# Kernel optimization log

Measured on AMD Instinct MI355X. Metric: run time of the kernel, lower is better.

The kernel has to match this reference:

```python
"""Interleaved hybrid streaming-encoder trunk, DEPTH post-norm (DeepNorm) layers.

Layer i uses token mixer (i mod 3): 0 = chunked gated linear attention (GLA),
1 = multi-head latent attention (MLA, DeepSeek-V3 style) with a decoupled rotary key,
2 = short gated depthwise convolution (LFM2 style). Each token mixer is followed by
a dense squared-ReLU MLP, and then by a sigmoid-gated per-layer input embedding.
All token mixing is chunk-causal with chunks of CHUNK frames.

Inputs:  x (BATCH, SEQ, D_MODEL) f32, p (DEPTH, BATCH, SEQ, 256) f32,
         positions (BATCH, SEQ) int32 absolute frame indices, plus weights.
Output:  (BATCH, SEQ, D_MODEL).
"""
import jax, jax.numpy as jnp
from jax import lax

D_MODEL = 1024
BATCH = 8
SEQ = 2048
DEPTH = 4

CHUNK = 64
N_MIXERS = 3
N_GLA = (DEPTH + 2) // 3
N_MLA = (DEPTH + 1) // 3
N_CONV = DEPTH // 3
ALPHA = (2 * DEPTH) ** 0.25
BETA = (8 * DEPTH) ** -0.25
LN_EPS = 1e-5
RMS_EPS = 1e-6
PLE_DIM = 256
D_FF = 4 * D_MODEL
MAX_OFFSET = 4096

GLA_HEADS = 4
GLA_DK = D_MODEL // 2 // GLA_HEADS
GLA_DV = D_MODEL // GLA_HEADS
GLA_GATE_RANK = 16
GLA_TAU = 16.0
GLA_HK = GLA_HEADS * GLA_DK
GLA_HV = GLA_HEADS * GLA_DV
GLA_SPLITS = [GLA_HK, 2 * GLA_HK, 2 * GLA_HK + GLA_HV, 2 * GLA_HK + GLA_HV + D_MODEL]
GLA_IN = 2 * GLA_HK + GLA_HV + D_MODEL + GLA_GATE_RANK

MLA_HEADS = 8
MLA_NOPE = 128
MLA_ROPE = 64
MLA_V = 128
MLA_Q_RANK = 256
MLA_KV_RANK = 256
MLA_IN = MLA_Q_RANK + MLA_KV_RANK + MLA_ROPE
ROPE_BASE = 10000.0
Q_BLOCK = 128

CONV_WIDTH = 3


def layer_norm(x, g, b):
    xf = x.astype(jnp.float32)
    mu = jnp.mean(xf, -1, keepdims=True)
    var = jnp.mean(jnp.square(xf - mu), -1, keepdims=True)
    return ((xf - mu) * lax.rsqrt(var + LN_EPS) * g + b).astype(x.dtype)


def rms_norm(x, g):
    xf = x.astype(jnp.float32)
    return (xf * lax.rsqrt(jnp.mean(xf * xf, -1, keepdims=True) + RMS_EPS) * g).astype(x.dtype)


def rope(x, cos, sin):
    x1, x2 = jnp.split(x, 2, axis=-1)
    return jnp.concatenate([x1 * cos - x2 * sin, x2 * cos + x1 * sin], axis=-1)


def gla_mixer(x, w_in, w_gate_up, b_gate, norm_g, w_out):
    B_, S_, _ = x.shape
    nc = S_ // CHUNK
    q, k, v, r, g_lr = jnp.split(x @ w_in, GLA_SPLITS, axis=-1)
    log_a = jax.nn.log_sigmoid((g_lr @ w_gate_up + b_gate).astype(jnp.float32)) / GLA_TAU

    def to_chunks(t, d):
        return t.astype(jnp.float32).reshape(B_, nc, CHUNK, GLA_HEADS, d).transpose(1, 0, 3, 2, 4)

    qc = to_chunks(q, GLA_DK) * GLA_DK ** -0.5
    kc = to_chunks(k, GLA_DK)
    vc = to_chunks(v, GLA_DV)
    lc = to_chunks(log_a, GLA_DK)

    def step(state, inp):
        q_, k_, v_, la = inp
        L = jnp.cumsum(la, axis=2)
        decay = jnp.exp(-jnp.abs(L[:, :, :, None, :] - L[:, :, None, :, :]))
        scores = jnp.einsum('bhtd,bhsd,bhtsd->bhts', q_, k_, decay)
        o = scores @ v_ + (q_ * jnp.exp(L)) @ state
        L_end = L[:, :, -1:, :]
        state = (jnp.exp(L_end[:, :, 0, :, None]) * state
                 + jnp.einsum('bhsd,bhse->bhde', k_ * jnp.exp(L_end - L), v_))
        return state, o

    s0 = jnp.zeros((B_, GLA_HEADS, GLA_DK, GLA_DV), jnp.float32)
    _, o = lax.scan(step, s0, (qc, kc, vc, lc))
    o = o.transpose(1, 0, 3, 2, 4).reshape(B_, S_, GLA_HEADS, GLA_DV)
    o = rms_norm(o, norm_g).reshape(B_, S_, GLA_HV) * jax.nn.silu(r.astype(jnp.float32))
    return o.astype(x.dtype) @ w_out


def mla_mixer(x, cos, sin, w_in, q_norm, kv_norm, w_uq, w_ukv, w_out):
    B_, S_, _ = x.shape
    c_q, c_kv, k_rope = jnp.split(x @ w_in, [MLA_Q_RANK, MLA_Q_RANK + MLA_KV_RANK], axis=-1)
    q = (rms_norm(c_q, q_norm) @ w_uq).reshape(B_, S_, MLA_HEADS, MLA_NOPE + MLA_ROPE)
    kv = (rms_norm(c_kv, kv_norm) @ w_ukv).reshape(B_, S_, MLA_HEADS, MLA_NOPE + MLA_V)
    q_nope, q_rope = jnp.split(q, [MLA_NOPE], axis=-1)
    k_nope, v = jnp.split(kv, [MLA_NOPE], axis=-1)
    q_rope = rope(q_rope, cos[:, :, None, :], sin[:, :, None, :])
    k_rope = rope(k_rope, cos, sin)
    qf = jnp.concatenate([q_nope.astype(jnp.float32), q_rope.astype(jnp.float32)], axis=-1)
    qf = qf * (MLA_NOPE + MLA_ROPE) ** -0.5
    kf = jnp.concatenate([k_nope.astype(jnp.float32),
                          jnp.broadcast_to(k_rope.astype(jnp.float32)[:, :, None, :],
                                           (B_, S_, MLA_HEADS, MLA_ROPE))], axis=-1)
    n_qb = S_ // Q_BLOCK
    q_blocks = qf.reshape(B_, n_qb, Q_BLOCK, MLA_HEADS, MLA_NOPE + MLA_ROPE).transpose(1, 0, 2, 3, 4)
    key_chunk = jnp.arange(S_) // CHUNK

    def attend(args):
        qb, bi = args
        q_chunk = (bi * Q_BLOCK + jnp.arange(Q_BLOCK)) // CHUNK
        s = jnp.einsum('bqhd,bkhd->bhqk', qb, kf)
        s = jnp.where(key_chunk[None, :] <= q_chunk[:, None], s, -jnp.inf)
        pr = jax.nn.softmax(s, axis=-1)
        return jnp.einsum('bhqk,bkhd->bqhd', pr.astype(v.dtype), v)

    o = lax.map(attend, (q_blocks, jnp.arange(n_qb)))
    o = o.transpose(1, 0, 2, 3, 4).reshape(B_, S_, MLA_HEADS * MLA_V)
    return o.astype(x.dtype) @ w_out


def conv_mixer(x, w_in, conv_w, w_out):
    b, c, u = jnp.split(x @ w_in, 3, axis=-1)
    z = lax.conv_general_dilated(c * u, conv_w[:, None, :], window_strides=(1,),
                                 padding=[(CONV_WIDTH - 1, 0)],
                                 dimension_numbers=('NWC', 'WIO', 'NWC'),
                                 feature_group_count=D_MODEL)
    return (b * z) @ w_out


def sq_relu_mlp(x, w1, w2):
    return jnp.square(jax.nn.relu(x @ w1)) @ w2


def setup_inputs(seed: int = 0) -> dict:
    key = jax.random.key(seed)
    ks = jax.random.split(key, 24)

    def nrm(i, shape, scale):
        return jax.random.normal(ks[i], shape, jnp.float32) * scale

    x = nrm(0, (BATCH, SEQ, D_MODEL), 1.0)
    p = nrm(1, (DEPTH, BATCH, SEQ, PLE_DIM), 1.0)
    offsets = jax.random.randint(ks[2], (BATCH, 1), 0, MAX_OFFSET, dtype=jnp.int32)
    positions = (offsets + jnp.arange(SEQ, dtype=jnp.int32)[None, :]).astype(jnp.int32)
    return {
        'x': x,
        'p': p,
        'positions': positions,
        'gla_w_in': nrm(3, (N_GLA, D_MODEL, GLA_IN), D_MODEL ** -0.5),
        'gla_w_gate_up': nrm(4, (N_GLA, GLA_GATE_RANK, GLA_HK), GLA_GATE_RANK ** -0.5),
        'gla_b_gate': nrm(5, (N_GLA, GLA_HK), 0.1),
        'gla_norm_g': 1.0 + nrm(6, (N_GLA, GLA_DV), 0.01),
        'gla_w_out': nrm(7, (N_GLA, GLA_HV, D_MODEL), GLA_HV ** -0.5 * BETA),
        'mla_w_in': nrm(8, (N_MLA, D_MODEL, MLA_IN), D_MODEL ** -0.5),
        'mla_q_norm': 1.0 + nrm(9, (N_MLA, MLA_Q_RANK), 0.01),
        'mla_kv_norm': 1.0 + nrm(10, (N_MLA, MLA_KV_RANK), 0.01),
        'mla_w_uq': nrm(11, (N_MLA, MLA_Q_RANK, MLA_HEADS * (MLA_NOPE + MLA_ROPE)), MLA_Q_RANK ** -0.5),
        'mla_w_ukv': nrm(12, (N_MLA, MLA_KV_RANK, MLA_HEADS * (MLA_NOPE + MLA_V)), MLA_KV_RANK ** -0.5),
        'mla_w_out': nrm(13, (N_MLA, MLA_HEADS * MLA_V, D_MODEL), (MLA_HEADS * MLA_V) ** -0.5 * BETA),
        'conv_w_in': nrm(14, (N_CONV, D_MODEL, 3 * D_MODEL), D_MODEL ** -0.5),
        'conv_w': nrm(15, (N_CONV, CONV_WIDTH, D_MODEL), CONV_WIDTH ** -0.5),
        'conv_w_out': nrm(16, (N_CONV, D_MODEL, D_MODEL), D_MODEL ** -0.5 * BETA),
        'ln_g': 1.0 + nrm(17, (DEPTH, 2, D_MODEL), 0.01),
        'ln_b': nrm(18, (DEPTH, 2, D_MODEL), 0.01),
        'mlp_w1': nrm(19, (DEPTH, D_MODEL, D_FF), D_MODEL ** -0.5),
        'mlp_w2': nrm(20, (DEPTH, D_FF, D_MODEL), D_FF ** -0.5 * BETA),
        'ple_w_gate': nrm(21, (DEPTH, D_MODEL, D_MODEL), D_MODEL ** -0.5),
        'ple_w_proj': nrm(22, (DEPTH, PLE_DIM, D_MODEL), PLE_DIM ** -0.5),
    }


def reference(x, p, positions, gla_w_in, gla_w_gate_up, gla_b_gate, gla_norm_g, gla_w_out,
              mla_w_in, mla_q_norm, mla_kv_norm, mla_w_uq, mla_w_ukv, mla_w_out,
              conv_w_in, conv_w, conv_w_out, ln_g, ln_b, mlp_w1, mlp_w2,
              ple_w_gate, ple_w_proj):
    inv_freq = ROPE_BASE ** (-jnp.arange(0, MLA_ROPE // 2, dtype=jnp.float32) * (2.0 / MLA_ROPE))
    ang = positions.astype(jnp.float32)[..., None] * inv_freq
    cos, sin = jnp.cos(ang), jnp.sin(ang)
    for i in range(DEPTH):
        j = i // N_MIXERS
        kind = i % N_MIXERS
        if kind == 0:
            h = gla_mixer(x, gla_w_in[j], gla_w_gate_up[j], gla_b_gate[j], gla_norm_g[j], gla_w_out[j])
        elif kind == 1:
            h = mla_mixer(x, cos, sin, mla_w_in[j], mla_q_norm[j], mla_kv_norm[j],
                          mla_w_uq[j], mla_w_ukv[j], mla_w_out[j])
        else:
            h = conv_mixer(x, conv_w_in[j], conv_w[j], conv_w_out[j])
        x = layer_norm(ALPHA * x + h, ln_g[i, 0], ln_b[i, 0])
        x = layer_norm(ALPHA * x + sq_relu_mlp(x, mlp_w1[i], mlp_w2[i]), ln_g[i, 1], ln_b[i, 1])
        x = x + jax.nn.sigmoid(x @ ple_w_gate[i]) * (p[i] @ ple_w_proj[i])
    return x
```

## Files before the change

kernel.hip:

```cpp
#include <hip/hip_runtime.h>
#include <hip/hip_cooperative_groups.h>
#include <cstdint>
#include <cstdio>
namespace cg = cooperative_groups;

constexpr int NB = 8, S = 2048, D = 1024, M = NB * S, DEPTH = 4, CH = 64, NCH = S / CH;
constexpr int FF = 4096, PLE = 256;
constexpr int GLA_IN = 3088, GH = 4, GDK = 128, GDV = 256, GHK = 512, GHV = 1024, GRANK = 16;
constexpr int MLA_IN = 576, MLA_INP = 768, MH = 8, MNOPE = 128, MROPE = 64, MV = 128, MQK = 192;
constexpr float ALPHA = 1.6817928305074290860622509524664f;
constexpr float LN_EPS = 1e-5f, RMS_EPS = 1e-6f;

#define LAS __attribute__((address_space(3)))
typedef unsigned short bf16_t;
__device__ __forceinline__ float ldf(const float* p, size_t i) { return p[i]; }
__device__ __forceinline__ float ldf(const bf16_t* p, size_t i) { return __uint_as_float(((unsigned)p[i]) << 16); }
__device__ __forceinline__ unsigned f2bf(float f) { unsigned u = __float_as_uint(f); return (u + 0x7fffu + ((u >> 16) & 1u)) >> 16; }
__device__ __forceinline__ unsigned pk2(float lo, float hi) { return f2bf(lo) | (f2bf(hi) << 16); }
__device__ __forceinline__ float bflo(unsigned w) { return __uint_as_float(w << 16); }
__device__ __forceinline__ float bfhi(unsigned w) { return __uint_as_float(w & 0xffff0000u); }
__device__ __forceinline__ void stf(float* p, size_t i, float v) { p[i] = v; }
__device__ __forceinline__ void stf(bf16_t* p, size_t i, float v) { p[i] = (bf16_t)f2bf(v); }
__device__ __forceinline__ float wave_sum(float v) {
#pragma unroll
// ... 140 lines not shown
        __builtin_amdgcn_s_waitcnt(0); __builtin_amdgcn_wave_barrier();
    }
}
template <class T, class TO> __device__ __forceinline__ void conv_mix(const T* bcu, int ld, const float* cw, TO* a, int Mloc) {
    GSTRIDE(idx, (size_t)Mloc * D) {
        const int c = (int)(idx % D); const size_t m = idx / D; const int t = (int)(m % S);
        float z = 0.f;
#pragma unroll
        for (int j = 0; j < 3; ++j) { const int dt = 2 - j; if (t - dt >= 0) { const size_t mm = m - dt; z += cw[j * D + c] * ldf(bcu, mm * ld + D + c) * ldf(bcu, mm * ld + 2 * D + c); } }
        stf(a, idx, ldf(bcu, m * ld + c) * z);
    }
}

template <class T, class TO> __device__ __forceinline__ void gla_state2(const T* proj, const float* DEC, TO* ST, int nb) {
    GSTRIDE(idx, (size_t)nb * GH * GDK * GDV) {
        const int dk = (int)(idx % GDK), dv = (int)((idx / GDK) % GDV), h = (int)((idx / (GDV * GDK)) % GH), b = (int)(idx / ((size_t)GDV * GDK * GH));
        float st = 0.f;
        for (int n = 0; n < NCH; ++n) {
            stf(ST, (((size_t)(b * GH + h) * NCH + n) * GDV + dv) * GDK + dk, st);
            const size_t m0 = (size_t)b * S + n * CH; float acc = 0.f;
            for (int s = 0; s < CH; ++s) { const size_t m = m0 + s; acc += ldf(proj, m * 4096 + 1536 + h * GDK + dk) * ldf(proj, m * 4096 + 2048 + h * GDV + dv); }
            st = DEC[((size_t)b * NCH + n) * GHK + h * GDK + dk] * (st + acc);
        }
    }
}
namespace pg8 {
#define PG8_LAS __attribute__((address_space(3)))
typedef unsigned short bf16_t;
typedef short bf16x8 __attribute__((ext_vector_type(8)));
typedef float f32x4 __attribute__((ext_vector_type(4)));
typedef unsigned u32x4 __attribute__((ext_vector_type(4)));
constexpr int BM = 256, BK = 64, HALF = 128, HTB = HALF * BK * 2  , STAGE_BYTES = 8 * HTB, NXCD = 8, WGM = 8;

__host__ __device__ __forceinline__ int lds_byte(int r, int c) { const int st = (r >> 4) * 2 + (c >> 5), rr = r & 15, cc = c & 31, ob = rr * 64 + cc * 2; return st * 1024 + (ob ^ (((ob >> 9) & 1) << 5)); }
__host__ __device__ __forceinline__ void stage_rc(int b, int& R, int& C) { const int st = b / 1024, sb = b % 1024, swz = sb ^ (((sb >> 9) & 1) << 5); R = (st >> 1) * 16 + swz / 64; C = (st & 1) * 32 + (swz % 64) / 2; }
__host__ __device__ __forceinline__ int perm32(int rho) { const int n = rho >> 4, i = rho & 15; return 8 * (i >> 2) + 4 * n + (i & 3); }

struct Unit { int pm, pn; };
struct Gemm { const bf16_t* A; const bf16_t* Bt; int M, N, K; };

struct StaticOrder {
    int nM, nN, nwg, G, c;
    __host__ __device__ void init(int M, int N, int G_, int c_) { nM = M / BM; nN = N / BM; nwg = nM * nN; G = G_; c = c_; }
    __host__ __device__ bool next(int i, Unit& u) const {
        const long L = (long)i * G + c; if (L >= nwg) return false;
        int wgid = (int)L; { const int q = nwg / NXCD, r = nwg % NXCD, xcd = wgid % NXCD, off = wgid / NXCD; wgid = (xcd < r ? xcd * (q + 1) : r * (q + 1) + (xcd - r) * q) + off; }
// ... 337 lines not shown
            const bf16x8 bfrag = *(const bf16x8*)(wlr + (size_t)fr * D + k0);
#pragma unroll
            for (int rt = 0; rt < 4; ++rt) { const bf16x8 afrag = *(const bf16x8*)(xb + (m0 + rt * 16 + fr) * D + k0); acc[rt] = __builtin_amdgcn_mfma_f32_16x16x32_bf16(afrag, bfrag, acc[rt], 0, 0, 0); }
        }
#pragma unroll
        for (int rt = 0; rt < 4; ++rt)
#pragma unroll
            for (int e = 0; e < 4; ++e) part[(wave * 64 + rt * 16 + fq * 4 + e) * 16 + fr] = acc[rt][e];
        __syncthreads();
#pragma unroll
        for (int i = 0; i < 2; ++i) { const int o = tid + 512 * i; float s = 0.f;
#pragma unroll
            for (int w = 0; w < 8; ++w) s += part[w * 1024 + o];
            G[o] = s; }
        __syncthreads();
        const int ch = tid; float w[GRANK];
#pragma unroll
        for (int r = 0; r < GRANK; ++r) w[r] = wgu[r * GHK + ch];
        const float bias = bg[ch]; float run = 0.f;
        for (int t = 0; t < CH; ++t) {
            float z = bias;
#pragma unroll
            for (int r4 = 0; r4 < 4; ++r4) { const f32x4v g = *(const LAS f32x4v*)(G + t * 16 + r4 * 4); z += g[0] * w[4 * r4] + g[1] * w[4 * r4 + 1] + g[2] * w[4 * r4 + 2] + g[3] * w[4 * r4 + 3]; }
            run += log_sigmoid(z) * (1.f / 16.f);
            L[(m0 + t) * GHK + ch] = run;
        }
        DEC[(size_t)cn * GHK + ch] = expf(run);
        __syncthreads();
    }
}
}

namespace gla {
typedef short s16x4 __attribute__((ext_vector_type(4)));
typedef float f32x16 __attribute__((ext_vector_type(16)));
typedef unsigned u32x4 __attribute__((ext_vector_type(4)));
typedef unsigned u32x2 __attribute__((ext_vector_type(2)));
__device__ __forceinline__ unsigned cvtpk(float lo, float hi) { typedef float f2 __attribute__((ext_vector_type(2))); typedef __bf16 b2 __attribute__((ext_vector_type(2))); f2 v = {lo, hi}; b2 b = __builtin_convertvector(v, b2); return __builtin_bit_cast(unsigned, b); }
__device__ __forceinline__ float half_sum(float v) { auto rr = __builtin_amdgcn_permlane32_swap(__float_as_uint(v), __float_as_uint(v), false, false); return __uint_as_float(rr[0]) + __uint_as_float(rr[1]); }
__device__ __forceinline__ bf16x8 trfrag(LAS unsigned char* p0, LAS unsigned char* p1) {
    const s16x4 lo = __builtin_bit_cast(s16x4, __builtin_amdgcn_ds_read_tr16_b64_v4i16((LAS s16x4*)p0)), hh = __builtin_bit_cast(s16x4, __builtin_amdgcn_ds_read_tr16_b64_v4i16((LAS s16x4*)p1));
    return (bf16x8){lo[0], lo[1], lo[2], lo[3], hh[0], hh[1], hh[2], hh[3]};
}
constexpr int QRS = 272, VRS2 = 576;
constexpr int QT_BYTES = 64 * QRS, OFF_QP = 0, OFF_QN = QT_BYTES, OFF_KP = 2 * QT_BYTES, OFF_KN = 3 * QT_BYTES, OFF_V = 4 * QT_BYTES, OFF_SSQ = OFF_V + 64 * VRS2;
__device__ __forceinline__ void out_phase(LAS unsigned char* lds, const bf16_t* __restrict__ proj, const bf16_t* __restrict__ ST, const float* __restrict__ ng, bf16_t* __restrict__ og, int bid, int nblk, int tid) {
    const int lane = tid & 63, wave = __builtin_amdgcn_readfirstlane(tid >> 6), r32 = lane & 31, hi = lane >> 5;
// ... 191 lines not shown
            xb_add(&bar[XB_XGEN(b.x)], 1u);
            asm volatile("s_waitcnt vmcnt(0)" ::: "memory");
        } else {
            XB_SPIN(xb_ld(&bar[XB_XGEN(b.x)]) == gen, bar);
            __builtin_amdgcn_fence(__ATOMIC_ACQUIRE, "agent");
            asm volatile("s_waitcnt vmcnt(0)" ::: "memory");
        }
    }
    __syncthreads();
}

typedef float f32x4 __attribute__((ext_vector_type(4)));
typedef unsigned v4u __attribute__((ext_vector_type(4)));
typedef unsigned v2u __attribute__((ext_vector_type(2)));
constexpr int NWAVES = 8, NTHREADS = 512;
constexpr int LDS_BYTES = 147456, MISC_OFF = 131072 + 320, CW_BAR = 4096;
constexpr size_t MiB = 1u << 20;
constexpr size_t WS_CTL = 0, WS_CS = 1 * MiB, WS_WSET0 = 5 * MiB, WS_WSET1 = 32 * MiB, WS_B0 = 59 * MiB, WS_B1 = 91 * MiB, WS_BIG = 123 * MiB, WS_AUX = 251 * MiB, WS_PP = 299 * MiB, WS_GLR = 331 * MiB, WS_END = 332 * MiB;
constexpr size_t WO_IN = 0, WO_UQ = 786432, WO_UKV = 1179648, WO_OUT = 3145728, WO_W1 = 4194304, WO_W2 = 8388608, WO_G = 12582912, WO_P = 13631488, WO_LR = 13893632, WO_END = 13910016;
static_assert(WO_END * 2 <= 27 * MiB, "weight set fits its 27 MiB");

struct Args { const void* in[23]; float* out; unsigned char* ws; };

struct Ctx { int tid, lane, wave, gw, ngw, bid, nblk; LAS unsigned char* lds; };

__device__ __forceinline__ void tr_matrix(const Ctx& c, const float* W, int ldw, int K, int N, bf16_t* WT) {
    LAS float* scr = (LAS float*)(c.lds + c.wave * 16384);
    const int nblk = N / 32, nitems = (K / 64) * nblk, lane = c.lane;
    for (int it = c.gw; it < nitems; it += c.ngw) {
        const int kb = it / nblk, nb = it % nblk, k0 = 64 * kb, n0 = 32 * nb;
#pragma unroll 8
        for (int i = 0; i < 32; ++i) { const int kk = 2 * i + (lane >> 5); scr[kk * 33 + (lane & 31)] = W[(size_t)(k0 + kk) * ldw + n0 + (lane & 31)]; }
        asm volatile("s_waitcnt lgkmcnt(0)" ::: "memory");
        const int ch = lane & 7;
#pragma unroll
        for (int j = 0; j < 4; ++j) { const int n = (lane >> 3) + 8 * j; const LAS float* s = scr + (8 * ch) * 33 + n;
            v4u o; o.x = pk2(s[0 * 33], s[1 * 33]); o.y = pk2(s[2 * 33], s[3 * 33]); o.z = pk2(s[4 * 33], s[5 * 33]); o.w = pk2(s[6 * 33], s[7 * 33]);
            *(v4u*)(WT + (size_t)(n0 + n) * K + k0 + 8 * ch) = o; }
        asm volatile("s_waitcnt lgkmcnt(0)" ::: "memory");
    }
}
__device__ __forceinline__ void convert_weights(const Ctx& c, const Args& a, int i, bf16_t* WS) {
    const int j = i / 3, kind = i % 3;
    if (kind == 0) {
        tr_matrix(c, (const float*)a.in[3] + (size_t)j * D * GLA_IN, GLA_IN, D, 3072, WS + WO_IN);
        tr_matrix(c, (const float*)a.in[7] + (size_t)j * GHV * D, D, GHV, D, WS + WO_OUT);
        { const float* Wl = (const float*)a.in[3] + (size_t)j * D * GLA_IN + 3072;
          for (int e = c.bid * NTHREADS + c.tid; e < D * GRANK; e += c.nblk * NTHREADS) { const int k = e >> 4, n = e & 15; WS[WO_LR + (size_t)n * D + k] = (bf16_t)f2bf(Wl[(size_t)k * GLA_IN + n]); } }
    } else if (kind == 1) {
        tr_matrix(c, (const float*)a.in[8] + (size_t)j * D * MLA_IN, MLA_IN, D, MLA_IN, WS + WO_IN);
        { unsigned zz = 0u; asm volatile("" : "+v"(zz));
          for (size_t e = (size_t)c.bid * NTHREADS + c.tid; e < (size_t)(MLA_INP - MLA_IN) * D / 8; e += (size_t)c.nblk * NTHREADS) *((v4u*)(WS + WO_IN + (size_t)MLA_IN * D) + e) = (v4u){zz, zz, zz, zz}; }
        tr_matrix(c, (const float*)a.in[11] + (size_t)j * 256 * 1536, 1536, 256, 1536, WS + WO_UQ);
        tr_matrix(c, (const float*)a.in[12] + (size_t)j * 256 * 2048, 2048, 256, 2048, WS + WO_UKV);
        tr_matrix(c, (const float*)a.in[13] + (size_t)j * D * D, D, D, D, WS + WO_OUT);
    } else {
        tr_matrix(c, (const float*)a.in[14] + (size_t)j * D * 3 * D, 3 * D, D, 3 * D, WS + WO_IN);
        tr_matrix(c, (const float*)a.in[16] + (size_t)j * D * D, D, D, D, WS + WO_OUT);
    }
    tr_matrix(c, (const float*)a.in[19] + (size_t)i * D * FF, FF, D, FF, WS + WO_W1);
    tr_matrix(c, (const float*)a.in[20] + (size_t)i * FF * D, D, FF, D, WS + WO_W2);
    tr_matrix(c, (const float*)a.in[21] + (size_t)i * D * D, D, D, D, WS + WO_G);
    tr_matrix(c, (const float*)a.in[22] + (size_t)i * PLE * D, D, PLE, D, WS + WO_P);
}
__device__ __forceinline__ void cvt_rows(const Ctx& c, const float* src, bf16_t* dst, size_t n) {
    for (size_t e = (size_t)c.bid * NTHREADS + c.tid; e < n / 4; e += (size_t)c.nblk * NTHREADS) { const f32x4 v = ((const f32x4*)src)[e]; v2u o; o.x = pk2(v.x, v.y); o.y = pk2(v.z, v.w); ((v2u*)dst)[e] = o; }
}
__device__ __forceinline__ void ln_pass(const Ctx& c, float* X, const float* g, const float* b, bf16_t* xb) {
    for (int m = c.gw; m < M; m += c.ngw) {
        f32x4* xr = (f32x4*)(X + (size_t)m * D) + c.lane;
        f32x4 v[4]; float s = 0.f;
#pragma unroll
        for (int j = 0; j < 4; ++j) { v[j] = xr[64 * j]; s += (v[j].x + v[j].y) + (v[j].z + v[j].w); }
        const float mean = wave_sum(s) * (1.f / D); float s2 = 0.f;
#pragma unroll
        for (int j = 0; j < 4; ++j) { v[j] = v[j] - mean; s2 += (v[j].x * v[j].x + v[j].y * v[j].y) + (v[j].z * v[j].z + v[j].w * v[j].w); }
        const float rstd = 1.f / sqrtf(wave_sum(s2) * (1.f / D) + LN_EPS);
        v2u* o8 = (v2u*)(xb + (size_t)m * D) + c.lane;
#pragma unroll
        for (int j = 0; j < 4; ++j) { const f32x4 gg = ((const f32x4*)g)[c.lane + 64 * j], bb = ((const f32x4*)b)[c.lane + 64 * j]; const f32x4 o = v[j] * rstd * gg + bb;
            xr[64 * j] = o; v2u w; w.x = pk2(o.x, o.y); w.y = pk2(o.z, o.w); o8[64 * j] = w; }
    }
}


enum { T_NOP = 0, T_PROLOGUE, T_GEMM_BF16, T_GEMM_RELU2, T_GEMM_RES, T_GEMM_PLE, T_GLA_LUNIT, T_GLA_STATE, T_GLA_OUT, T_GEMM_GLA, T_MLA_PREP, T_MLA_QROPE, T_MLA_ATTN, T_CONVMIX, T_LN, T_PCVT, T_WCVT };
struct Op { int type, sync, n0, n1; const void *a0, *a1, *a2, *a3, *a4; void *o0, *o1, *o2; };

__device__ __forceinline__ int n_mixer_steps(int kind) { return kind == 2 ? 2 : (kind == 1 ? 6 : 4); }
__device__ __forceinline__ void decode(const Args& a, int i, int s, Op& op) {
    unsigned char* ws = a.ws;
    const int j = i / 3, kind = i % 3, nm = n_mixer_steps(kind);
    bf16_t* W = (bf16_t*)(ws + ((i & 1) ? WS_WSET1 : WS_WSET0));
    bf16_t* B0 = (bf16_t*)(ws + WS_B0); bf16_t* B1 = (bf16_t*)(ws + WS_B1); bf16_t* BIG = (bf16_t*)(ws + WS_BIG); bf16_t* AUX = (bf16_t*)(ws + WS_AUX); bf16_t* PP = (bf16_t*)(ws + WS_PP);
    float* XR = a.out; float* CS = (float*)(ws + WS_CS); float* GLR = (float*)(ws + WS_GLR);
    op.type = T_NOP; op.sync = 1; op.n0 = 0; op.n1 = 0; op.a0 = op.a1 = op.a2 = op.a3 = op.a4 = nullptr; op.o0 = op.o1 = op.o2 = nullptr;
    if (s < nm) {
        if (kind == 0) {
            bf16_t* PROJ = BIG; float* L = (float*)(ws + WS_B1); bf16_t* ST = AUX; float* DEC = GLR;
            switch (s) {
            case 0: op.type = T_GLA_LUNIT; op.a0 = B0; op.a1 = W + WO_LR; op.a2 = (const float*)a.in[4] + (size_t)j * GRANK * GHK; op.a3 = (const float*)a.in[5] + (size_t)j * GHK; op.o0 = L; op.o1 = DEC; break;
            case 1: op.type = T_GEMM_GLA; op.a0 = B0; op.a1 = W + WO_IN; op.n0 = 3072; op.n1 = D; op.o0 = PROJ; op.a2 = L; break;
            case 2: op.type = T_GLA_STATE; op.a0 = PROJ; op.a1 = DEC; op.o0 = ST; break;
            default: op.type = T_GLA_OUT; op.a0 = PROJ; op.a1 = ST; op.a2 = (const float*)a.in[6] + (size_t)j * GDV; op.o0 = B1; break;
            }
        } else if (kind == 1) {
            bf16_t* Cb = AUX; bf16_t* cqn = AUX + (size_t)12 * MiB; bf16_t* ckvn = AUX + (size_t)16 * MiB; bf16_t* kr = AUX + (size_t)20 * MiB;
            bf16_t* q = BIG; bf16_t* kv = BIG + (size_t)24 * MiB;
            switch (s) {
            case 0: op.type = T_GEMM_BF16; op.a0 = B0; op.a1 = W + WO_IN; op.n0 = MLA_INP; op.n1 = D; op.o0 = Cb; break;
            case 1: op.type = T_MLA_PREP; op.a0 = Cb; op.a1 = (const float*)a.in[9] + j * 256; op.a2 = (const float*)a.in[10] + j * 256; op.a3 = CS; op.o0 = cqn; op.o1 = ckvn; op.o2 = kr; break;
            case 2: op.type = T_GEMM_BF16; op.sync = 0; op.a0 = cqn; op.a1 = W + WO_UQ; op.n0 = 1536; op.n1 = 256; op.o0 = q; break;
            case 3: op.type = T_GEMM_BF16; op.a0 = ckvn; op.a1 = W + WO_UKV; op.n0 = 2048; op.n1 = 256; op.o0 = kv; break;
            case 4: op.type = T_MLA_QROPE; op.a0 = CS; op.o0 = q; break;
            default: op.type = T_MLA_ATTN; op.a0 = q; op.a1 = kv; op.a2 = kr; op.o0 = B1; break;
            }
        } else {
            if (s == 0) { op.type = T_GEMM_BF16; op.a0 = B0; op.a1 = W + WO_IN; op.n0 = 3 * D; op.n1 = D; op.o0 = BIG; }
            else { op.type = T_CONVMIX; op.a0 = BIG; op.a1 = (const float*)a.in[15] + (size_t)j * 3 * D; op.o0 = B1; }
        }
    } else {
        switch (s - nm) {
        case 0: op.type = T_GEMM_RES; op.a0 = B1; op.a1 = W + WO_OUT; op.n0 = D; op.n1 = D; op.a2 = (i == 0) ? (const float*)a.in[0] : XR; op.o0 = XR; break;
        case 1: op.type = T_LN; op.sync = 0; op.a0 = (const float*)a.in[17] + (size_t)(2 * i) * D; op.a1 = (const float*)a.in[18] + (size_t)(2 * i) * D; op.o0 = XR; op.o1 = B0; break;
        case 2: op.type = T_PCVT; op.sync = 0; op.a0 = (const float*)a.in[1] + (size_t)i * M * PLE; op.o0 = AUX; break;
        case 3: op.type = (i + 1 < DEPTH) ? T_WCVT : T_NOP; op.n0 = i + 1; op.o0 = ws + (((i + 1) & 1) ? WS_WSET1 : WS_WSET0); break;
        case 4: op.type = T_GEMM_RELU2; op.sync = 0; op.a0 = B0; op.a1 = W + WO_W1; op.n0 = FF; op.n1 = D; op.o0 = BIG; break;
        case 5: op.type = T_GEMM_BF16; op.a0 = AUX; op.a1 = W + WO_P; op.n0 = D; op.n1 = PLE; op.o0 = PP; break;
        case 6: op.type = T_GEMM_RES; op.a0 = BIG; op.a1 = W + WO_W2; op.n0 = D; op.n1 = FF; op.a2 = XR; op.o0 = XR; break;
        case 7: op.type = T_LN; op.a0 = (const float*)a.in[17] + (size_t)(2 * i + 1) * D; op.a1 = (const float*)a.in[18] + (size_t)(2 * i + 1) * D; op.o0 = XR; op.o1 = B1; break;
        default: op.type = T_GEMM_PLE; op.sync = (i + 1 < DEPTH) ? 1 : 0; op.a0 = B1; op.a1 = W + WO_G; op.n0 = D; op.n1 = D; op.a2 = PP; op.o0 = XR; op.o1 = B0; break;
        }
    }
}

#define RUN_GEMM(EPI_T, ...) do { pg8::Gemm g_{(const bf16_t*)op.a0, (const bf16_t*)op.a1, M, op.n0, op.n1}; pg8::StaticOrder S_; S_.init(M, op.n0, c.nblk, c.bid); \
    EPI_T E_{__VA_ARGS__}; pg8::gemm_phase<EPI_T, pg8::StaticOrder, true, true>(c.lds, g_, S_, E_); } while (0)

__global__ void __launch_bounds__(NTHREADS, 2) mega_fwd(Args a) {
    extern __shared__ __attribute__((aligned(16))) unsigned char lds_raw[];
    cg::grid_group grid = cg::this_grid();
    { LAS unsigned* z = (LAS unsigned*)(lds_raw) + MISC_OFF / 4; if (threadIdx.x < 32) z[threadIdx.x] = 0u; }
    __syncthreads();
    (void)xcd_barrier_post((unsigned*)(a.ws + WS_CTL) + CW_BAR, (volatile LAS unsigned*)((LAS unsigned char*)lds_raw + MISC_OFF) + 8);
    bool first_sync = true;
    for (int i = -1; i < DEPTH; ++i) {
        const int ns = (i < 0) ? 1 : n_mixer_steps(i % 3) + 9;
        for (int s = 0; s < ns; ++s) {
            Ctx c; c.tid = tid_now(); c.bid = bid_now(); c.lane = c.tid & 63; c.wave = __builtin_amdgcn_readfirstlane(c.tid >> 6); c.nblk = nblk_now(); c.gw = c.bid * NWAVES + c.wave; c.ngw = c.nblk * NWAVES; c.lds = (LAS unsigned char*)lds_raw;
            Op op;
            if (i < 0) { op.type = T_PROLOGUE; op.sync = 1; op.n0 = op.n1 = 0; op.a0 = op.a1 = op.a2 = op.a3 = op.a4 = nullptr; op.o0 = op.o1 = op.o2 = nullptr; }
            else decode(a, i, s, op);
            switch (op.type) {
            case T_PROLOGUE: {
                const int* pos = (const int*)a.in[2]; float* CS = (float*)(a.ws + WS_CS);
                for (size_t e = (size_t)c.bid * NTHREADS + c.tid; e < (size_t)M * 32; e += (size_t)c.nblk * NTHREADS) {
                    const int jj = (int)(e & 31); const size_t m = e >> 5; const float ang = (float)pos[m] * inv_freq(jj);
                    float sn_, cs_; sincosf(ang, &sn_, &cs_); CS[m * 64 + jj] = cs_; CS[m * 64 + 32 + jj] = sn_;
                }
                cvt_rows(c, (const float*)a.in[0], (bf16_t*)(a.ws + WS_B0), (size_t)M * D);
                convert_weights(c, a, 0, (bf16_t*)(a.ws + WS_WSET0));
            } break;
            case T_GEMM_BF16: RUN_GEMM(pg8::EpiBf16<0>, (bf16_t*)op.o0, op.n0); break;
            case T_GEMM_RELU2: RUN_GEMM(pg8::EpiBf16<2>, (bf16_t*)op.o0, op.n0); break;
            case T_GEMM_RES: RUN_GEMM(pg8::EpiRes, (const float*)op.a2, (float*)op.o0, D, ALPHA); break;
            case T_GEMM_PLE: RUN_GEMM(pg8::EpiPle, (const float*)op.o0, (float*)op.o0, (const bf16_t*)op.a2, (bf16_t*)op.o1, D); break;
            case T_GLA_LUNIT: gla::l_units(c.lds, (const bf16_t*)op.a0, (const bf16_t*)op.a1, (const float*)op.a2, (const float*)op.a3, (float*)op.o0, (float*)op.o1, c.bid, c.nblk, c.tid); break;
            case T_GEMM_GLA: RUN_GEMM(pg8::EpiGla, (bf16_t*)op.o0, (const float*)op.a2); break;
            case T_GLA_STATE: gla::state_phase(c.lds, (const bf16_t*)op.a0, (const float*)op.a1, (bf16_t*)op.o0, c.bid, c.nblk, c.tid); break;
            case T_GLA_OUT: gla::out_phase(c.lds, (const bf16_t*)op.a0, (const bf16_t*)op.a1, (const float*)op.a2, (bf16_t*)op.o0, c.bid, c.nblk, c.tid); break;
            case T_MLA_PREP: mla_prep<bf16_t, bf16_t>((const bf16_t*)op.a0, MLA_INP, (const float*)op.a1, (const float*)op.a2, (const float*)op.a3, (bf16_t*)op.o0, (bf16_t*)op.o1, (bf16_t*)op.o2, M); break;
            case T_MLA_QROPE: mla_qrope<bf16_t>((bf16_t*)op.o0, (const float*)op.a0, M); break;
            case T_MLA_ATTN: mla::attn_phase(c.lds, (const bf16_t*)op.a0, (const bf16_t*)op.a1, (const bf16_t*)op.a2, (bf16_t*)op.o0, c.bid, c.nblk, c.tid); break;
            case T_CONVMIX: conv_mix<bf16_t, bf16_t>((const bf16_t*)op.a0, 3 * D, (const float*)op.a1, (bf16_t*)op.o0, M); break;
            case T_LN: ln_pass(c, (float*)op.o0, (const float*)op.a0, (const float*)op.a1, (bf16_t*)op.o1); break;
            case T_PCVT: cvt_rows(c, (const float*)op.a0, (bf16_t*)op.o0, (size_t)M * PLE); break;
            case T_WCVT: convert_weights(c, a, op.n0, (bf16_t*)op.o0); break;
            default: break;
            }
            if (op.sync) {
                if (first_sync) { grid.sync(); first_sync = false; }
                else { XcdBarrier bar; bar.bar = (unsigned*)(a.ws + WS_CTL) + CW_BAR; bar.x = xb_xcc_id(); bar.st = (volatile LAS unsigned*)((LAS unsigned char*)lds_raw + MISC_OFF) + 8; xcd_barrier(bar); }
            }
        }
    }
}

extern "C" void kernel_launch(void* const* d_in, const int* in_sizes, int n_in, void* d_out, int out_size, void* d_ws, size_t ws_size, hipStream_t stream) {
    static int grid = 0;
    if (grid == 0) {
        if (n_in != 23 || out_size != M * D || ws_size < WS_END) { fprintf(stderr, "kernel_launch: unexpected shapes/workspace (n_in %d out %d ws %zu need %zu)\n", n_in, out_size, ws_size, (size_t)WS_END); grid = -1; return; }
        int dev = 0, cus = 0, per_cu = 0;
        (void)hipGetDevice(&dev); (void)hipDeviceGetAttribute(&cus, hipDeviceAttributeMultiprocessorCount, dev);
        if (hipFuncSetAttribute((const void*)mega_fwd, hipFuncAttributeMaxDynamicSharedMemorySize, LDS_BYTES) != hipSuccess) { fprintf(stderr, "kernel_launch: hipFuncSetAttribute failed\n"); grid = -1; return; }
        (void)hipOccupancyMaxActiveBlocksPerMultiprocessor(&per_cu, (const void*)mega_fwd, NTHREADS, LDS_BYTES);
        if (per_cu < 1) { fprintf(stderr, "kernel_launch: occupancy query says %d blocks per CU\n", per_cu); grid = -1; return; }
        grid = cus;
    }
    if (grid < 0) return;
    if (hipMemsetAsync((char*)d_ws + WS_CTL, 0, 65536, stream) != hipSuccess) { fprintf(stderr, "kernel_launch: hipMemsetAsync failed\n"); return; }
    Args a{};
    for (int i = 0; i < 23; ++i) a.in[i] = d_in[i];
    a.out = (float*)d_out; a.ws = (unsigned char*)d_ws;
    void* args[] = {&a};
    hipError_t e = hipLaunchCooperativeKernel((const void*)mega_fwd, dim3(grid), dim3(NTHREADS), args, LDS_BYTES, stream);
// ... 3 lines not shown
```

Measured before the change: 3.263 ms.

## Vectorize conv mixer, flatten weight conversion, reload kernel args, add probe mode

Replaces the scalar conv mixer with a vectorized version that handles 4 rows by 8 channels per thread and reuses neighbouring-row products. Weight conversion now spreads all transpose tiles across waves through one flattened work list, and each tile loads its global data into registers before writing to LDS. The PE-row conversion unrolls four loads ahead, the GLA log-sigmoid uses hardware exp2/log intrinsics, and kernel arguments are read straight from the kernarg segment to lower register pressure. A compile-time PROBE_MASK timing hook is also added but stays off by default.

```diff
diff --git a/kernel.hip b/kernel.hip
--- a/kernel.hip
+++ b/kernel.hip
@@ -186,6 +186,33 @@
             for (int s = 0; s < CH; ++s) { const size_t m = m0 + s; acc += ldf(proj, m * 4096 + 1536 + h * GDK + dk) * ldf(proj, m * 4096 + 2048 + h * GDV + dv); }
             st = DEC[((size_t)b * NCH + n) * GHK + h * GDK + dk] * (st + acc);
         }
+    }
+}
+
+__device__ __forceinline__ void conv_mix_vec(const bf16_t* __restrict__ bcu, const float* __restrict__ cw, bf16_t* __restrict__ out) {
+    typedef unsigned u4 __attribute__((ext_vector_type(4))); typedef float f4 __attribute__((ext_vector_type(4)));
+    GSTRIDE(idx, (size_t)(M / 4) * (D / 8)) {
+        const int cg = (int)(idx % (D / 8)); const size_t m0 = (idx / (D / 8)) * 4; const int c0 = cg * 8; const bool first = (m0 % S) == 0;
+        float w[3][8];
+#pragma unroll
+        for (int j = 0; j < 3; ++j) { const f4 a0 = *(const f4*)(cw + j * D + c0), a1 = *(const f4*)(cw + j * D + c0 + 4); w[j][0] = a0[0]; w[j][1] = a0[1]; w[j][2] = a0[2]; w[j][3] = a0[3]; w[j][4] = a1[0]; w[j][5] = a1[1]; w[j][6] = a1[2]; w[j][7] = a1[3]; }
+        u4 cv[6], uv[6], bv[4];
+#pragma unroll
+        for (int k = 0; k < 6; ++k) { const bool ok = (k >= 2) || !first; const size_t mm = ok ? (m0 + k - 2) : m0; cv[k] = *(const u4*)(bcu + mm * (3 * D) + D + c0); uv[k] = *(const u4*)(bcu + mm * (3 * D) + 2 * D + c0);
+            if (!ok) { cv[k] = (u4){0u, 0u, 0u, 0u}; } }
+#pragma unroll
+        for (int t = 0; t < 4; ++t) bv[t] = *(const u4*)(bcu + (m0 + t) * (3 * D) + c0);
+        float cu[6][8];
+#pragma unroll
+        for (int k = 0; k < 6; ++k)
+#pragma unroll
+            for (int e = 0; e < 4; ++e) { cu[k][2 * e] = bflo(cv[k][e]) * bflo(uv[k][e]); cu[k][2 * e + 1] = bfhi(cv[k][e]) * bfhi(uv[k][e]); }
+#pragma unroll
+        for (int t = 0; t < 4; ++t) { u4 o;
+#pragma unroll
+            for (int e = 0; e < 4; ++e) { const float z0 = w[0][2 * e] * cu[t][2 * e] + w[1][2 * e] * cu[t + 1][2 * e] + w[2][2 * e] * cu[t + 2][2 * e], z1 = w[0][2 * e + 1] * cu[t][2 * e + 1] + w[1][2 * e + 1] * cu[t + 1][2 * e + 1] + w[2][2 * e + 1] * cu[t + 2][2 * e + 1];
+                o[e] = pk2(bflo(bv[t][e]) * z0, bfhi(bv[t][e]) * z1); }
+            *(u4*)(out + (m0 + t) * D + c0) = o; }
     }
 }
 namespace pg8 {
@@ -569,7 +596,7 @@
             float z = bias;
 #pragma unroll
             for (int r4 = 0; r4 < 4; ++r4) { const f32x4v g = *(const LAS f32x4v*)(G + t * 16 + r4 * 4); z += g[0] * w[4 * r4] + g[1] * w[4 * r4 + 1] + g[2] * w[4 * r4 + 2] + g[3] * w[4 * r4 + 3]; }
-            run += log_sigmoid(z) * (1.f / 16.f);
+            run += (fminf(z, 0.f) - __builtin_amdgcn_logf(1.f + __builtin_amdgcn_exp2f(-fabsf(z) * 1.4426950408889634f)) * 0.69314718055994531f) * (1.f / 16.f);
             L[(m0 + t) * GHK + ch] = run;
         }
         DEC[(size_t)cn * GHK + ch] = expf(run);
@@ -807,49 +834,64 @@
 
 struct Args { const void* in[23]; float* out; unsigned char* ws; };
 
+__device__ __forceinline__ const void* karg(int k) { const __attribute__((address_space(4))) unsigned long long* p = (const __attribute__((address_space(4))) unsigned long long*)__builtin_amdgcn_kernarg_segment_ptr(); asm volatile("" : "+s"(p)); return (const void*)p[k]; }
+#define KIN(k) karg(k)
+#define KOUT ((float*)karg(23))
+#define KWS ((unsigned char*)karg(24))
 struct Ctx { int tid, lane, wave, gw, ngw, bid, nblk; LAS unsigned char* lds; };
 
-__device__ __forceinline__ void tr_matrix(const Ctx& c, const float* W, int ldw, int K, int N, bf16_t* WT) {
+__device__ __forceinline__ void tr_item(const Ctx& c, const float* W, int ldw, int K, int N, bf16_t* WT, int it) {
     LAS float* scr = (LAS float*)(c.lds + c.wave * 16384);
-    const int nblk = N / 32, nitems = (K / 64) * nblk, lane = c.lane;
-    for (int it = c.gw; it < nitems; it += c.ngw) {
-        const int kb = it / nblk, nb = it % nblk, k0 = 64 * kb, n0 = 32 * nb;
-#pragma unroll 8
-        for (int i = 0; i < 32; ++i) { const int kk = 2 * i + (lane >> 5); scr[kk * 33 + (lane & 31)] = W[(size_t)(k0 + kk) * ldw + n0 + (lane & 31)]; }
-        asm volatile("s_waitcnt lgkmcnt(0)" ::: "memory");
-        const int ch = lane & 7;
-#pragma unroll
-        for (int j = 0; j < 4; ++j) { const int n = (lane >> 3) + 8 * j; const LAS float* s = scr + (8 * ch) * 33 + n;
-            v4u o; o.x = pk2(s[0 * 33], s[1 * 33]); o.y = pk2(s[2 * 33], s[3 * 33]); o.z = pk2(s[4 * 33], s[5 * 33]); o.w = pk2(s[6 * 33], s[7 * 33]);
-            *(v4u*)(WT + (size_t)(n0 + n) * K + k0 + 8 * ch) = o; }
-        asm volatile("s_waitcnt lgkmcnt(0)" ::: "memory");
-    }
+    const int nblk = N / 32, lane = c.lane;
+    const int kb = it / nblk, nb = it % nblk, k0 = 64 * kb, n0 = 32 * nb;
+    float v[32];
+#pragma unroll
+    for (int i = 0; i < 32; ++i) v[i] = W[(size_t)(k0 + 2 * i + (lane >> 5)) * ldw + n0 + (lane & 31)];
+#pragma unroll
+    for (int i = 0; i < 32; ++i) scr[(2 * i + (lane >> 5)) * 33 + (lane & 31)] = v[i];
+    asm volatile("s_waitcnt lgkmcnt(0)" ::: "memory");
+    const int ch = lane & 7;
+#pragma unroll
+    for (int j = 0; j < 4; ++j) { const int n = (lane >> 3) + 8 * j; const LAS float* s = scr + (8 * ch) * 33 + n;
+        v4u o; o.x = pk2(s[0 * 33], s[1 * 33]); o.y = pk2(s[2 * 33], s[3 * 33]); o.z = pk2(s[4 * 33], s[5 * 33]); o.w = pk2(s[6 * 33], s[7 * 33]);
+        *(v4u*)(WT + (size_t)(n0 + n) * K + k0 + 8 * ch) = o; }
+    asm volatile("s_waitcnt lgkmcnt(0)" ::: "memory");
 }
 __device__ __forceinline__ void convert_weights(const Ctx& c, const Args& a, int i, bf16_t* WS) {
     const int j = i / 3, kind = i % 3;
-    if (kind == 0) {
-        tr_matrix(c, (const float*)a.in[3] + (size_t)j * D * GLA_IN, GLA_IN, D, 3072, WS + WO_IN);
-        tr_matrix(c, (const float*)a.in[7] + (size_t)j * GHV * D, D, GHV, D, WS + WO_OUT);
-        { const float* Wl = (const float*)a.in[3] + (size_t)j * D * GLA_IN + 3072;
-          for (int e = c.bid * NTHREADS + c.tid; e < D * GRANK; e += c.nblk * NTHREADS) { const int k = e >> 4, n = e & 15; WS[WO_LR + (size_t)n * D + k] = (bf16_t)f2bf(Wl[(size_t)k * GLA_IN + n]); } }
-    } else if (kind == 1) {
-        tr_matrix(c, (const float*)a.in[8] + (size_t)j * D * MLA_IN, MLA_IN, D, MLA_IN, WS + WO_IN);
-        { unsigned zz = 0u; asm volatile("" : "+v"(zz));
-          for (size_t e = (size_t)c.bid * NTHREADS + c.tid; e < (size_t)(MLA_INP - MLA_IN) * D / 8; e += (size_t)c.nblk * NTHREADS) *((v4u*)(WS + WO_IN + (size_t)MLA_IN * D) + e) = (v4u){zz, zz, zz, zz}; }
-        tr_matrix(c, (const float*)a.in[11] + (size_t)j * 256 * 1536, 1536, 256, 1536, WS + WO_UQ);
-        tr_matrix(c, (const float*)a.in[12] + (size_t)j * 256 * 2048, 2048, 256, 2048, WS + WO_UKV);
-        tr_matrix(c, (const float*)a.in[13] + (size_t)j * D * D, D, D, D, WS + WO_OUT);
-    } else {
-        tr_matrix(c, (const float*)a.in[14] + (size_t)j * D * 3 * D, 3 * D, D, 3 * D, WS + WO_IN);
-        tr_matrix(c, (const float*)a.in[16] + (size_t)j * D * D, D, D, D, WS + WO_OUT);
-    }
-    tr_matrix(c, (const float*)a.in[19] + (size_t)i * D * FF, FF, D, FF, WS + WO_W1);
-    tr_matrix(c, (const float*)a.in[20] + (size_t)i * FF * D, D, FF, D, WS + WO_W2);
-    tr_matrix(c, (const float*)a.in[21] + (size_t)i * D * D, D, D, D, WS + WO_G);
-    tr_matrix(c, (const float*)a.in[22] + (size_t)i * PLE * D, D, PLE, D, WS + WO_P);
+    const float* Wa; int lda_, Ka, Na; const float* Wb = nullptr; int ldb_ = 0, Kb = 64, Nb = 0; const float* Wc = nullptr; int ldc_ = 0, Kc = 64, Nc = 0; const float* Wo;
+    if (kind == 0) { Wa = (const float*)KIN(3) + (size_t)j * D * GLA_IN; lda_ = GLA_IN; Ka = D; Na = 3072; Wo = (const float*)KIN(7) + (size_t)j * GHV * D; }
+    else if (kind == 1) { Wa = (const float*)KIN(8) + (size_t)j * D * MLA_IN; lda_ = MLA_IN; Ka = D; Na = MLA_IN; Wb = (const float*)KIN(11) + (size_t)j * 256 * 1536; ldb_ = 1536; Kb = 256; Nb = 1536;
+        Wc = (const float*)KIN(12) + (size_t)j * 256 * 2048; ldc_ = 2048; Kc = 256; Nc = 2048; Wo = (const float*)KIN(13) + (size_t)j * D * D; }
+    else { Wa = (const float*)KIN(14) + (size_t)j * D * 3 * D; lda_ = 3 * D; Ka = D; Na = 3 * D; Wo = (const float*)KIN(16) + (size_t)j * D * D; }
+    const int na = (Ka / 64) * (Na / 32), nb_ = (Kb / 64) * (Nb / 32), nc = (Kc / 64) * (Nc / 32), no = (D / 64) * (D / 32), n1 = (D / 64) * (FF / 32), n2 = (FF / 64) * (D / 32), ng = no, np = (PLE / 64) * (D / 32);
+    const int total = na + nb_ + nc + no + n1 + n2 + ng + np;
+    for (int it = c.gw; it < total; it += c.ngw) {
+        int r = it; const float* W; int ldw, K, N; bf16_t* WT;
+        if (r < n1) { W = (const float*)KIN(19) + (size_t)i * D * FF; ldw = FF; K = D; N = FF; WT = WS + WO_W1; }
+        else if ((r -= n1) < n2) { W = (const float*)KIN(20) + (size_t)i * FF * D; ldw = D; K = FF; N = D; WT = WS + WO_W2; }
+        else if ((r -= n2) < na) { W = Wa; ldw = lda_; K = Ka; N = Na; WT = WS + WO_IN; }
+        else if ((r -= na) < no) { W = Wo; ldw = D; K = D; N = D; WT = WS + WO_OUT; }
+        else if ((r -= no) < ng) { W = (const float*)KIN(21) + (size_t)i * D * D; ldw = D; K = D; N = D; WT = WS + WO_G; }
+        else if ((r -= ng) < np) { W = (const float*)KIN(22) + (size_t)i * PLE * D; ldw = D; K = PLE; N = D; WT = WS + WO_P; }
+        else if ((r -= np) < nb_) { W = Wb; ldw = ldb_; K = Kb; N = Nb; WT = WS + WO_UQ; }
+        else { r -= nb_; W = Wc; ldw = ldc_; K = Kc; N = Nc; WT = WS + WO_UKV; }
+        tr_item(c, W, ldw, K, N, WT, r);
+    }
+    if (kind == 0) { const float* Wl = (const float*)KIN(3) + (size_t)j * D * GLA_IN + 3072;
+        for (int e = c.bid * NTHREADS + c.tid; e < D * GRANK; e += c.nblk * NTHREADS) { const int k = e >> 4, n = e & 15; WS[WO_LR + (size_t)n * D + k] = (bf16_t)f2bf(Wl[(size_t)k * GLA_IN + n]); } }
+    if (kind == 1) { unsigned zz = 0u; asm volatile("" : "+v"(zz));
+        for (size_t e = (size_t)c.bid * NTHREADS + c.tid; e < (size_t)(MLA_INP - MLA_IN) * D / 8; e += (size_t)c.nblk * NTHREADS) *((v4u*)(WS + WO_IN + (size_t)MLA_IN * D) + e) = (v4u){zz, zz, zz, zz}; }
 }
 __device__ __forceinline__ void cvt_rows(const Ctx& c, const float* src, bf16_t* dst, size_t n) {
-    for (size_t e = (size_t)c.bid * NTHREADS + c.tid; e < n / 4; e += (size_t)c.nblk * NTHREADS) { const f32x4 v = ((const f32x4*)src)[e]; v2u o; o.x = pk2(v.x, v.y); o.y = pk2(v.z, v.w); ((v2u*)dst)[e] = o; }
+    const size_t stride = (size_t)c.nblk * NTHREADS;
+    for (size_t e = (size_t)c.bid * NTHREADS + c.tid; e < n / 4; e += 4 * stride) {
+        f32x4 v[4];
+#pragma unroll
+        for (int k = 0; k < 4; ++k) if (e + k * stride < n / 4) v[k] = ((const f32x4*)src)[e + k * stride];
+#pragma unroll
+        for (int k = 0; k < 4; ++k) if (e + k * stride < n / 4) { v2u o; o.x = pk2(v[k].x, v[k].y); o.y = pk2(v[k].z, v[k].w); ((v2u*)dst)[e + k * stride] = o; }
+    }
 }
 __device__ __forceinline__ void ln_pass(const Ctx& c, float* X, const float* g, const float* b, bf16_t* xb) {
     for (int m = c.gw; m < M; m += c.ngw) {
@@ -874,27 +916,27 @@
 
 __device__ __forceinline__ int n_mixer_steps(int kind) { return kind == 2 ? 2 : (kind == 1 ? 6 : 4); }
 __device__ __forceinline__ void decode(const Args& a, int i, int s, Op& op) {
-    unsigned char* ws = a.ws;
+    unsigned char* ws = KWS;
     const int j = i / 3, kind = i % 3, nm = n_mixer_steps(kind);
     bf16_t* W = (bf16_t*)(ws + ((i & 1) ? WS_WSET1 : WS_WSET0));
     bf16_t* B0 = (bf16_t*)(ws + WS_B0); bf16_t* B1 = (bf16_t*)(ws + WS_B1); bf16_t* BIG = (bf16_t*)(ws + WS_BIG); bf16_t* AUX = (bf16_t*)(ws + WS_AUX); bf16_t* PP = (bf16_t*)(ws + WS_PP);
-    float* XR = a.out; float* CS = (float*)(ws + WS_CS); float* GLR = (float*)(ws + WS_GLR);
+    float* XR = KOUT; float* CS = (float*)(ws + WS_CS); float* GLR = (float*)(ws + WS_GLR);
     op.type = T_NOP; op.sync = 1; op.n0 = 0; op.n1 = 0; op.a0 = op.a1 = op.a2 = op.a3 = op.a4 = nullptr; op.o0 = op.o1 = op.o2 = nullptr;
     if (s < nm) {
         if (kind == 0) {
             bf16_t* PROJ = BIG; float* L = (float*)(ws + WS_B1); bf16_t* ST = AUX; float* DEC = GLR;
             switch (s) {
-            case 0: op.type = T_GLA_LUNIT; op.a0 = B0; op.a1 = W + WO_LR; op.a2 = (const float*)a.in[4] + (size_t)j * GRANK * GHK; op.a3 = (const float*)a.in[5] + (size_t)j * GHK; op.o0 = L; op.o1 = DEC; break;
+            case 0: op.type = T_GLA_LUNIT; op.a0 = B0; op.a1 = W + WO_LR; op.a2 = (const float*)KIN(4) + (size_t)j * GRANK * GHK; op.a3 = (const float*)KIN(5) + (size_t)j * GHK; op.o0 = L; op.o1 = DEC; break;
             case 1: op.type = T_GEMM_GLA; op.a0 = B0; op.a1 = W + WO_IN; op.n0 = 3072; op.n1 = D; op.o0 = PROJ; op.a2 = L; break;
             case 2: op.type = T_GLA_STATE; op.a0 = PROJ; op.a1 = DEC; op.o0 = ST; break;
-            default: op.type = T_GLA_OUT; op.a0 = PROJ; op.a1 = ST; op.a2 = (const float*)a.in[6] + (size_t)j * GDV; op.o0 = B1; break;
+            default: op.type = T_GLA_OUT; op.a0 = PROJ; op.a1 = ST; op.a2 = (const float*)KIN(6) + (size_t)j * GDV; op.o0 = B1; break;
             }
         } else if (kind == 1) {
             bf16_t* Cb = AUX; bf16_t* cqn = AUX + (size_t)12 * MiB; bf16_t* ckvn = AUX + (size_t)16 * MiB; bf16_t* kr = AUX + (size_t)20 * MiB;
             bf16_t* q = BIG; bf16_t* kv = BIG + (size_t)24 * MiB;
             switch (s) {
             case 0: op.type = T_GEMM_BF16; op.a0 = B0; op.a1 = W + WO_IN; op.n0 = MLA_INP; op.n1 = D; op.o0 = Cb; break;
-            case 1: op.type = T_MLA_PREP; op.a0 = Cb; op.a1 = (const float*)a.in[9] + j * 256; op.a2 = (const float*)a.in[10] + j * 256; op.a3 = CS; op.o0 = cqn; op.o1 = ckvn; op.o2 = kr; break;
+            case 1: op.type = T_MLA_PREP; op.a0 = Cb; op.a1 = (const float*)KIN(9) + j * 256; op.a2 = (const float*)KIN(10) + j * 256; op.a3 = CS; op.o0 = cqn; op.o1 = ckvn; op.o2 = kr; break;
             case 2: op.type = T_GEMM_BF16; op.sync = 0; op.a0 = cqn; op.a1 = W + WO_UQ; op.n0 = 1536; op.n1 = 256; op.o0 = q; break;
             case 3: op.type = T_GEMM_BF16; op.a0 = ckvn; op.a1 = W + WO_UKV; op.n0 = 2048; op.n1 = 256; op.o0 = kv; break;
             case 4: op.type = T_MLA_QROPE; op.a0 = CS; op.o0 = q; break;
@@ -902,18 +944,18 @@
             }
         } else {
             if (s == 0) { op.type = T_GEMM_BF16; op.a0 = B0; op.a1 = W + WO_IN; op.n0 = 3 * D; op.n1 = D; op.o0 = BIG; }
-            else { op.type = T_CONVMIX; op.a0 = BIG; op.a1 = (const float*)a.in[15] + (size_t)j * 3 * D; op.o0 = B1; }
+            else { op.type = T_CONVMIX; op.a0 = BIG; op.a1 = (const float*)KIN(15) + (size_t)j * 3 * D; op.o0 = B1; }
         }
     } else {
         switch (s - nm) {
-        case 0: op.type = T_GEMM_RES; op.a0 = B1; op.a1 = W + WO_OUT; op.n0 = D; op.n1 = D; op.a2 = (i == 0) ? (const float*)a.in[0] : XR; op.o0 = XR; break;
-        case 1: op.type = T_LN; op.sync = 0; op.a0 = (const float*)a.in[17] + (size_t)(2 * i) * D; op.a1 = (const float*)a.in[18] + (size_t)(2 * i) * D; op.o0 = XR; op.o1 = B0; break;
-        case 2: op.type = T_PCVT; op.sync = 0; op.a0 = (const float*)a.in[1] + (size_t)i * M * PLE; op.o0 = AUX; break;
+        case 0: op.type = T_GEMM_RES; op.a0 = B1; op.a1 = W + WO_OUT; op.n0 = D; op.n1 = D; op.a2 = (i == 0) ? (const float*)KIN(0) : XR; op.o0 = XR; break;
+        case 1: op.type = T_LN; op.sync = 0; op.a0 = (const float*)KIN(17) + (size_t)(2 * i) * D; op.a1 = (const float*)KIN(18) + (size_t)(2 * i) * D; op.o0 = XR; op.o1 = B0; break;
+        case 2: op.type = T_PCVT; op.sync = 0; op.a0 = (const float*)KIN(1) + (size_t)i * M * PLE; op.o0 = AUX; break;
         case 3: op.type = (i + 1 < DEPTH) ? T_WCVT : T_NOP; op.n0 = i + 1; op.o0 = ws + (((i + 1) & 1) ? WS_WSET1 : WS_WSET0); break;
         case 4: op.type = T_GEMM_RELU2; op.sync = 0; op.a0 = B0; op.a1 = W + WO_W1; op.n0 = FF; op.n1 = D; op.o0 = BIG; break;
         case 5: op.type = T_GEMM_BF16; op.a0 = AUX; op.a1 = W + WO_P; op.n0 = D; op.n1 = PLE; op.o0 = PP; break;
         case 6: op.type = T_GEMM_RES; op.a0 = BIG; op.a1 = W + WO_W2; op.n0 = D; op.n1 = FF; op.a2 = XR; op.o0 = XR; break;
-        case 7: op.type = T_LN; op.a0 = (const float*)a.in[17] + (size_t)(2 * i + 1) * D; op.a1 = (const float*)a.in[18] + (size_t)(2 * i + 1) * D; op.o0 = XR; op.o1 = B1; break;
+        case 7: op.type = T_LN; op.a0 = (const float*)KIN(17) + (size_t)(2 * i + 1) * D; op.a1 = (const float*)KIN(18) + (size_t)(2 * i + 1) * D; op.o0 = XR; op.o1 = B1; break;
         default: op.type = T_GEMM_PLE; op.sync = (i + 1 < DEPTH) ? 1 : 0; op.a0 = B1; op.a1 = W + WO_G; op.n0 = D; op.n1 = D; op.a2 = PP; op.o0 = XR; op.o1 = B0; break;
         }
     }
@@ -927,24 +969,29 @@
     cg::grid_group grid = cg::this_grid();
     { LAS unsigned* z = (LAS unsigned*)(lds_raw) + MISC_OFF / 4; if (threadIdx.x < 32) z[threadIdx.x] = 0u; }
     __syncthreads();
-    (void)xcd_barrier_post((unsigned*)(a.ws + WS_CTL) + CW_BAR, (volatile LAS unsigned*)((LAS unsigned char*)lds_raw + MISC_OFF) + 8);
+    (void)xcd_barrier_post((unsigned*)(KWS + WS_CTL) + CW_BAR, (volatile LAS unsigned*)((LAS unsigned char*)lds_raw + MISC_OFF) + 8);
     bool first_sync = true;
     for (int i = -1; i < DEPTH; ++i) {
         const int ns = (i < 0) ? 1 : n_mixer_steps(i % 3) + 9;
-        for (int s = 0; s < ns; ++s) {
+#ifndef PROBE_MASK
+#define PROBE_MASK 0u
+#endif
+        for (int s2 = 0; s2 < ns * (PROBE_MASK ? 2 : 1); ++s2) {
+            const int s = PROBE_MASK ? (s2 >> 1) : s2;
             Ctx c; c.tid = tid_now(); c.bid = bid_now(); c.lane = c.tid & 63; c.wave = __builtin_amdgcn_readfirstlane(c.tid >> 6); c.nblk = nblk_now(); c.gw = c.bid * NWAVES + c.wave; c.ngw = c.nblk * NWAVES; c.lds = (LAS unsigned char*)lds_raw;
             Op op;
             if (i < 0) { op.type = T_PROLOGUE; op.sync = 1; op.n0 = op.n1 = 0; op.a0 = op.a1 = op.a2 = op.a3 = op.a4 = nullptr; op.o0 = op.o1 = op.o2 = nullptr; }
             else decode(a, i, s, op);
+            if (PROBE_MASK && (s2 & 1) && !((PROBE_MASK >> op.type) & 1u)) continue;
             switch (op.type) {
             case T_PROLOGUE: {
-                const int* pos = (const int*)a.in[2]; float* CS = (float*)(a.ws + WS_CS);
+                const int* pos = (const int*)KIN(2); float* CS = (float*)(KWS + WS_CS);
                 for (size_t e = (size_t)c.bid * NTHREADS + c.tid; e < (size_t)M * 32; e += (size_t)c.nblk * NTHREADS) {
                     const int jj = (int)(e & 31); const size_t m = e >> 5; const float ang = (float)pos[m] * inv_freq(jj);
                     float sn_, cs_; sincosf(ang, &sn_, &cs_); CS[m * 64 + jj] = cs_; CS[m * 64 + 32 + jj] = sn_;
                 }
-                cvt_rows(c, (const float*)a.in[0], (bf16_t*)(a.ws + WS_B0), (size_t)M * D);
-                convert_weights(c, a, 0, (bf16_t*)(a.ws + WS_WSET0));
+                cvt_rows(c, (const float*)KIN(0), (bf16_t*)(KWS + WS_B0), (size_t)M * D);
+                convert_weights(c, a, 0, (bf16_t*)(KWS + WS_WSET0));
             } break;
             case T_GEMM_BF16: RUN_GEMM(pg8::EpiBf16<0>, (bf16_t*)op.o0, op.n0); break;
             case T_GEMM_RELU2: RUN_GEMM(pg8::EpiBf16<2>, (bf16_t*)op.o0, op.n0); break;
@@ -957,7 +1004,7 @@
             case T_MLA_PREP: mla_prep<bf16_t, bf16_t>((const bf16_t*)op.a0, MLA_INP, (const float*)op.a1, (const float*)op.a2, (const float*)op.a3, (bf16_t*)op.o0, (bf16_t*)op.o1, (bf16_t*)op.o2, M); break;
             case T_MLA_QROPE: mla_qrope<bf16_t>((bf16_t*)op.o0, (const float*)op.a0, M); break;
             case T_MLA_ATTN: mla::attn_phase(c.lds, (const bf16_t*)op.a0, (const bf16_t*)op.a1, (const bf16_t*)op.a2, (bf16_t*)op.o0, c.bid, c.nblk, c.tid); break;
-            case T_CONVMIX: conv_mix<bf16_t, bf16_t>((const bf16_t*)op.a0, 3 * D, (const float*)op.a1, (bf16_t*)op.o0, M); break;
+            case T_CONVMIX: conv_mix_vec((const bf16_t*)op.a0, (const float*)op.a1, (bf16_t*)op.o0); break;
             case T_LN: ln_pass(c, (float*)op.o0, (const float*)op.a0, (const float*)op.a1, (bf16_t*)op.o1); break;
             case T_PCVT: cvt_rows(c, (const float*)op.a0, (bf16_t*)op.o0, (size_t)M * PLE); break;
             case T_WCVT: convert_weights(c, a, op.n0, (bf16_t*)op.o0); break;
@@ -965,7 +1012,7 @@
             }
             if (op.sync) {
                 if (first_sync) { grid.sync(); first_sync = false; }
-                else { XcdBarrier bar; bar.bar = (unsigned*)(a.ws + WS_CTL) + CW_BAR; bar.x = xb_xcc_id(); bar.st = (volatile LAS unsigned*)((LAS unsigned char*)lds_raw + MISC_OFF) + 8; xcd_barrier(bar); }
+                else { XcdBarrier bar; bar.bar = (unsigned*)(KWS + WS_CTL) + CW_BAR; bar.x = xb_xcc_id(); bar.st = (volatile LAS unsigned*)((LAS unsigned char*)lds_raw + MISC_OFF) + 8; xcd_barrier(bar); }
             }
         }
     }
```

New measurement: 2.951 ms. 9.5% less time.
